# Kernel tuning notes

Hardware: AMD Instinct MI355X
Metric: run time of the kernel (lower is better)

## Reference

```python
"""Hybrid autoregressive decoder trunk: DEPTH post-norm (DeepNorm) layers.

Layer i uses token mixer (i mod 2) alone:
  even layers: short gated convolution mixer  y = W_out(B * conv3(C * h)),  [B|C|h] = x W_in
  odd layers : gated DeltaNet linear attention (one combined q/k/v/z/beta/a projection,
               causal width-4 depthwise conv + SiLU on q/k/v, L2-normalised q/k,
               per-head data-dependent decay, chunked delta rule, gated RMSNorm, W_out)
Every layer is followed by a dense SwiGLU channel mixer. Each sub-layer is applied as
  x <- LayerNorm(alpha * x + f(x)),  alpha = (2*DEPTH)^(1/4).

Input : x (BATCH, SEQ, D_MODEL) float32 plus per-layer parameters (stacked per mixer type).
Output: (BATCH, SEQ, D_MODEL).
"""
import jax
import jax.numpy as jnp
from jax import lax
import numpy as np

D_MODEL = 2048
BATCH = 2
SEQ = 8192
DEPTH = 4

N_MIXERS = 2
SC_KERNEL = 3
DN_HEAD_DIM = 128
DN_KEY_HEADS = D_MODEL // DN_HEAD_DIM
DN_VALUE_HEADS = 2 * DN_KEY_HEADS
DN_KEY_DIM = DN_KEY_HEADS * DN_HEAD_DIM
DN_VALUE_DIM = DN_VALUE_HEADS * DN_HEAD_DIM
DN_QKV_DIM = 2 * DN_KEY_DIM + DN_VALUE_DIM
DN_PROJ_DIM = DN_QKV_DIM + DN_VALUE_DIM + 2 * DN_VALUE_HEADS
DN_CONV_KERNEL = 4
DN_CHUNK = 64
FFN_HIDDEN = -(-8 * D_MODEL // (3 * 256)) * 256
DEEPNORM_ALPHA = (2 * DEPTH) ** 0.25
DEEPNORM_BETA = (8 * DEPTH) ** -0.25
LN_EPS = 1e-5
RMS_EPS = 1e-6
N_SC_LAYERS = (DEPTH + 1) // 2
N_DN_LAYERS = DEPTH // 2


def layer_norm(x, gain, bias):
    xf = x.astype(jnp.float32)
    mu = jnp.mean(xf, -1, keepdims=True)
    var = jnp.mean(jnp.square(xf - mu), -1, keepdims=True)
    return ((xf - mu) * lax.rsqrt(var + LN_EPS) * gain + bias).astype(x.dtype)


def l2_normalize(t):
    return t * lax.rsqrt(jnp.sum(t * t, -1, keepdims=True) + RMS_EPS)


def causal_depthwise_conv(u, w):
    k = w.shape[0]
    s = u.shape[1]
    u_pad = jnp.pad(u, ((0, 0), (k - 1, 0), (0, 0)))
    out = u_pad[:, 0:s] * w[0]
    for j in range(1, k):
        out = out + u_pad[:, j:j + s] * w[j]
    return out


def short_conv_mixer(x, w_in, conv_w, w_out):
    proj = x @ w_in
    gate_b = proj[..., :D_MODEL]
    gate_c = proj[..., D_MODEL:2 * D_MODEL]
    h = proj[..., 2 * D_MODEL:]
    y = causal_depthwise_conv(gate_c * h, conv_w)
    return (gate_b * y) @ w_out


def chunk_gated_delta_rule(q, k, v, beta, g):
    b, s, h, dk = q.shape
    dv = v.shape[-1]
    c = DN_CHUNK
    n = s // c

    def blocks(t):
        return t.reshape(b, n, c, h, -1).transpose(0, 3, 1, 2, 4)

    q, k, v = blocks(q), blocks(k), blocks(v)
    beta = blocks(beta[..., None])[..., 0]
    g = lax.cumsum(blocks(g[..., None])[..., 0], axis=3)
    causal = jnp.tril(jnp.ones((c, c), dtype=bool))
    strict = jnp.tril(jnp.ones((c, c), dtype=bool), -1)
    decay = jnp.exp(jnp.where(causal, g[..., :, None] - g[..., None, :], -jnp.inf))
    k_beta = k * beta[..., None]
    v_beta = v * beta[..., None]
    a_kk = jnp.where(strict, jnp.einsum('bhncd,bhnmd->bhncm', k_beta, k) * decay, 0.0) + jnp.eye(c, dtype=q.dtype)
    rhs = jnp.concatenate([v_beta, k_beta * jnp.exp(g)[..., None]], axis=-1)
    sol = lax.linalg.triangular_solve(a_kk, rhs, left_side=True, lower=True)
    u = sol[..., :dv]
    w = sol[..., dv:]
    a_qk = jnp.einsum('bhncd,bhnmd->bhncm', q, k) * decay
    q_dec = q * jnp.exp(g)[..., None]
    k_tail = k * jnp.exp(g[..., -1:] - g)[..., None]
    chunk_decay = jnp.exp(g[..., -1])

    def step(state, inp):
        qd, kt, uc, wc, aqk, cd = inp
        v_new = uc - jnp.einsum('bhck,bhkv->bhcv', wc, state)
        o = jnp.einsum('bhck,bhkv->bhcv', qd, state) + jnp.einsum('bhcm,bhmv->bhcv', aqk, v_new)
        state = state * cd[..., None, None] + jnp.einsum('bhck,bhcv->bhkv', kt, v_new)
        return state, o

    xs = (jnp.moveaxis(q_dec, 2, 0), jnp.moveaxis(k_tail, 2, 0), jnp.moveaxis(u, 2, 0),
          jnp.moveaxis(w, 2, 0), jnp.moveaxis(a_qk, 2, 0), jnp.moveaxis(chunk_decay, 2, 0))
    _, o = lax.scan(step, jnp.zeros((b, h, dk, dv), q.dtype), xs)
    return o.transpose(1, 0, 3, 2, 4).reshape(b, s, h, dv)


def gated_deltanet(x, w_in, conv_w, a_log, dt_bias, norm_w, w_out):
    b, s, _ = x.shape
    proj = x @ w_in
    o1 = DN_QKV_DIM
    o2 = o1 + DN_VALUE_DIM
    o3 = o2 + DN_VALUE_HEADS
    qkv = proj[..., :o1]
    z = proj[..., o1:o2]
    beta_raw = proj[..., o2:o3]
    a_raw = proj[..., o3:]
    qkv = jax.nn.silu(causal_depthwise_conv(qkv, conv_w)).astype(jnp.float32)
    q = qkv[..., :DN_KEY_DIM].reshape(b, s, DN_KEY_HEADS, DN_HEAD_DIM)
    k = qkv[..., DN_KEY_DIM:2 * DN_KEY_DIM].reshape(b, s, DN_KEY_HEADS, DN_HEAD_DIM)
    v = qkv[..., 2 * DN_KEY_DIM:].reshape(b, s, DN_VALUE_HEADS, DN_HEAD_DIM)
    rep = DN_VALUE_HEADS // DN_KEY_HEADS
    q = jnp.repeat(l2_normalize(q) * (DN_HEAD_DIM ** -0.5), rep, axis=2)
    k = jnp.repeat(l2_normalize(k), rep, axis=2)
    beta = jax.nn.sigmoid(beta_raw.astype(jnp.float32))
    g = -jnp.exp(a_log.astype(jnp.float32)) * jax.nn.softplus(
        a_raw.astype(jnp.float32) + dt_bias.astype(jnp.float32))
    o = chunk_gated_delta_rule(q, k, v, beta, g)
    o = o * lax.rsqrt(jnp.mean(jnp.square(o), -1, keepdims=True) + RMS_EPS) * norm_w.astype(jnp.float32)
    o = o * jax.nn.silu(z.astype(jnp.float32).reshape(b, s, DN_VALUE_HEADS, DN_HEAD_DIM))
    return o.reshape(b, s, DN_VALUE_DIM).astype(x.dtype) @ w_out


def swiglu(x, w_gate_up, w_down):
    gu = x @ w_gate_up
    return (jax.nn.silu(gu[..., :FFN_HIDDEN]) * gu[..., FFN_HIDDEN:]) @ w_down


def setup_inputs(seed: int = 0) -> dict:
    key = jax.random.key(seed)
    ks = jax.random.split(key, 16)

    def normal(k, shape, scale):
        return jax.random.normal(k, shape, jnp.float32) * scale

    dt = jnp.exp(jax.random.uniform(ks[7], (N_DN_LAYERS, DN_VALUE_HEADS), jnp.float32,
                                    np.log(1e-3), np.log(1e-1)))
    return {
        'x': normal(ks[0], (BATCH, SEQ, D_MODEL), 1.0),
        'sc_w_in': normal(ks[1], (N_SC_LAYERS, D_MODEL, 3 * D_MODEL), D_MODEL ** -0.5),
        'sc_conv_w': normal(ks[2], (N_SC_LAYERS, SC_KERNEL, D_MODEL), SC_KERNEL ** -0.5),
        'sc_w_out': normal(ks[3], (N_SC_LAYERS, D_MODEL, D_MODEL), DEEPNORM_BETA * D_MODEL ** -0.5),
        'dn_w_in': normal(ks[4], (N_DN_LAYERS, D_MODEL, DN_PROJ_DIM), D_MODEL ** -0.5),
        'dn_conv_w': normal(ks[5], (N_DN_LAYERS, DN_CONV_KERNEL, DN_QKV_DIM), DN_CONV_KERNEL ** -0.5),
        'dn_a_log': jnp.log(jax.random.uniform(ks[6], (N_DN_LAYERS, DN_VALUE_HEADS), jnp.float32, 1.0, 16.0)),
        'dn_dt_bias': dt + jnp.log(-jnp.expm1(-dt)),
        'dn_norm_w': 1.0 + normal(ks[8], (N_DN_LAYERS, DN_HEAD_DIM), 0.01),
        'dn_w_out': normal(ks[9], (N_DN_LAYERS, DN_VALUE_DIM, D_MODEL), DEEPNORM_BETA * DN_VALUE_DIM ** -0.5),
        'ffn_w_gate_up': normal(ks[10], (DEPTH, D_MODEL, 2 * FFN_HIDDEN), D_MODEL ** -0.5),
        'ffn_w_down': normal(ks[11], (DEPTH, FFN_HIDDEN, D_MODEL), DEEPNORM_BETA * FFN_HIDDEN ** -0.5),
        'ln_gain': 1.0 + normal(ks[12], (DEPTH, 2, D_MODEL), 0.02),
        'ln_bias': normal(ks[13], (DEPTH, 2, D_MODEL), 0.02),
    }


def reference(x, sc_w_in, sc_conv_w, sc_w_out, dn_w_in, dn_conv_w, dn_a_log, dn_dt_bias,
              dn_norm_w, dn_w_out, ffn_w_gate_up, ffn_w_down, ln_gain, ln_bias):
    for i in range(DEPTH):
        j = i // N_MIXERS
        if i % N_MIXERS == 0:
            h = short_conv_mixer(x, sc_w_in[j], sc_conv_w[j], sc_w_out[j])
        else:
            h = gated_deltanet(x, dn_w_in[j], dn_conv_w[j], dn_a_log[j], dn_dt_bias[j],
                               dn_norm_w[j], dn_w_out[j])
        x = layer_norm(DEEPNORM_ALPHA * x + h, ln_gain[i, 0], ln_bias[i, 0])
        x = layer_norm(DEEPNORM_ALPHA * x + swiglu(x, ffn_w_gate_up[i], ffn_w_down[i]),
                       ln_gain[i, 1], ln_bias[i, 1])
    return x
```

## Files before the change

### kernel.hip

```cpp
#include <hip/hip_runtime.h>
#include <cstdio>
#include <cstdint>
namespace pg8 {
#define PG8_LAS __attribute__((address_space(3)))
typedef unsigned short bf16_t;
typedef short bf16x8 __attribute__((ext_vector_type(8)));
typedef float f32x4 __attribute__((ext_vector_type(4)));
typedef unsigned u32x4 __attribute__((ext_vector_type(4)));
constexpr int BM = 256, BK = 64, HALF = 128, HTB = HALF * BK * 2  , STAGE_BYTES = 8 * HTB, NXCD = 8, WGM = 8;

__host__ __device__ __forceinline__ int lds_byte(int r, int c) { const int st = (r >> 4) * 2 + (c >> 5), rr = r & 15, cc = c & 31, ob = rr * 64 + cc * 2; return st * 1024 + (ob ^ (((ob >> 9) & 1) << 5)); }
__host__ __device__ __forceinline__ void stage_rc(int b, int& R, int& C) { const int st = b / 1024, sb = b % 1024, swz = sb ^ (((sb >> 9) & 1) << 5); R = (st >> 1) * 16 + swz / 64; C = (st & 1) * 32 + (swz % 64) / 2; }
__host__ __device__ __forceinline__ int perm32(int rho) { const int n = rho >> 4, i = rho & 15; return 8 * (i >> 2) + 4 * n + (i & 3); }

struct Unit { int pm, pn; };
struct Gemm { const bf16_t* A; const bf16_t* Bt; int M, N, K; };

struct StaticOrder {
    int nM, nN, nwg, G, c;
    __host__ __device__ void init(int M, int N, int G_, int c_) { nM = M / BM; nN = N / BM; nwg = nM * nN; G = G_; c = c_; }
    __host__ __device__ bool next(int i, Unit& u) const {
        const long L = (long)i * G + c; if (L >= nwg) return false;
        int wgid = (int)L; { const int q = nwg / NXCD, r = nwg % NXCD, xcd = wgid % NXCD, off = wgid / NXCD; wgid = (xcd < r ? xcd * (q + 1) : r * (q + 1) + (xcd - r) * q) + off; }
        const int nig = WGM * nN, gid = wgid / nig, fm = gid * WGM, gsz = (nM - fm) < WGM ? (nM - fm) : WGM;
// ... 203 lines not shown

constexpr size_t MiB = 1u << 20;
constexpr size_t WS_CTL = 0, CTL_ZERO_BYTES = 1 * MiB;
constexpr size_t WS_W_SCIN = 1 * MiB;
constexpr size_t WS_W_SCOUT = WS_W_SCIN + 48 * MiB;
constexpr size_t WS_W_DNIN = WS_W_SCOUT + 16 * MiB;
constexpr size_t WS_W_BA = WS_W_DNIN + 96 * MiB;
constexpr size_t WS_W_DNOUT = WS_W_BA + 1 * MiB;
constexpr size_t WS_W_GU = WS_W_DNOUT + 32 * MiB;
constexpr size_t WS_W_DOWN = WS_W_GU + 176 * MiB;
constexpr size_t WS_XB = WS_W_DOWN + 88 * MiB;
constexpr size_t WS_BIGA = WS_XB + 64 * MiB;
constexpr size_t WS_QKV = WS_BIGA, WS_Z = WS_BIGA + 256 * MiB, WS_O = WS_BIGA;
constexpr size_t WS_GB = WS_BIGA, WS_CU = WS_BIGA + 64 * MiB, WS_A2 = WS_BIGA + 128 * MiB, WS_HID = WS_BIGA;
constexpr size_t WS_BIGB = WS_BIGA + 384 * MiB;
constexpr size_t WS_QC = WS_BIGB, WS_KC = WS_BIGB + 64 * MiB, WS_VC = WS_BIGB + 128 * MiB, WS_A3 = WS_BIGB + 256 * MiB, WS_H1 = WS_BIGB;
constexpr size_t WS_BA = WS_BIGB + 384 * MiB;
constexpr size_t WS_BETA = WS_BA + 4 * MiB, WS_DEC = WS_BETA + 2 * MiB;
constexpr size_t WS_GL = WS_DEC + 2 * MiB;
constexpr size_t WS_KF = WS_GL + 2 * MiB;
constexpr size_t WS_SC = WS_KF + 64 * MiB;
constexpr size_t WS_END = WS_SC + 8 * MiB;
constexpr size_t WS_WF = WS_BIGA, WS_UF = WS_BIGA + 128 * MiB, WS_QF = WS_BIGB + 256 * MiB, WS_AQKF = WS_BIGB + 320 * MiB;
constexpr size_t WS_O2 = WS_BIGB;
static_assert(WS_END <= (size_t)1476395008ull, "d_ws map exceeds the guaranteed workspace");
constexpr int CW_BAR = 4096;

constexpr int RING_OFF = 0, RING_BYTES = 131072;
constexpr int LDSCTL_OFF = RING_BYTES, MISC_OFF = LDSCTL_OFF + 320, PTAB_OFF = LDSCTL_OFF + 1024;
constexpr int LDS_BYTES = 147456;

#define GAS __attribute__((address_space(1)))
#define LAS __attribute__((address_space(3)))
typedef unsigned short bf16;
typedef unsigned v4u __attribute__((ext_vector_type(4)));
typedef unsigned v2u __attribute__((ext_vector_type(2)));
typedef float f32x4 __attribute__((ext_vector_type(4)));
typedef float f32x16 __attribute__((ext_vector_type(16)));
typedef short bf16x8 __attribute__((ext_vector_type(8)));
typedef GAS unsigned gu32;
#define RLX_AGENT __ATOMIC_RELAXED, __HIP_MEMORY_SCOPE_AGENT
#define LDS_WAIT() asm volatile("s_waitcnt lgkmcnt(0)" ::: "memory")
#define VM_WAIT() asm volatile("s_waitcnt vmcnt(0)" ::: "memory")
__device__ __forceinline__ unsigned pk2(float lo, float hi) { return pg8::cvt_pk_bf16(lo, hi); }
__device__ __forceinline__ float bf_lo(unsigned w) { return __uint_as_float(w << 16); }
__device__ __forceinline__ float bf_hi(unsigned w) { return __uint_as_float(w & 0xffff0000u); }
__device__ __forceinline__ float silu_f(float v) { return v * __builtin_amdgcn_rcpf(1.0f + __expf(-v)); }
// ... 294 lines not shown
            float pred = (S[0] * k0.x + S[1] * k0.y) + (S[2] * k0.z + S[3] * k0.w) + (S[4] * k1.x + S[5] * k1.y) + (S[6] * k1.z + S[7] * k1.w);
            pred = rowsum16(pred);
            const float delta = bt * (vt - at * pred);
            S[0] = at * S[0] + k0.x * delta; S[1] = at * S[1] + k0.y * delta; S[2] = at * S[2] + k0.z * delta; S[3] = at * S[3] + k0.w * delta;
            S[4] = at * S[4] + k1.x * delta; S[5] = at * S[5] + k1.y * delta; S[6] = at * S[6] + k1.z * delta; S[7] = at * S[7] + k1.w * delta;
            float o = (S[0] * q0.x + S[1] * q0.y) + (S[2] * q0.z + S[3] * q0.w) + (S[4] * q1.x + S[5] * q1.y) + (S[6] * q1.z + S[7] * q1.w);
            o = rowsum16(o);
            if (p == 0) ob[tt * 32 + vl] = o;
        }
        __syncthreads();
        if (tid < 256) { const int orow = tid >> 3, oc = (tid & 7) * 4; const f32x4 v = *(const LAS f32x4*)(ob + orow * 32 + oc);
            *(GAS f32x4*)(O + (row0 + (size_t)c * CT + orow) * VDIM + hv * HD + vq * 32 + oc) = v; }
    }
    __syncthreads();
}


constexpr int PL_Q = 0, PL_KT = 16384, PL_K = 32768, PL_V = 49152, PL_A = 81920, PL_SM = 114688, PL_WST = 0;
__device__ __forceinline__ int rm_addr(int row, int col) { return row * 256 + (((col >> 3) ^ (row & 15)) << 4) + (col & 7) * 2; }
__device__ __forceinline__ int kt_addr(int d, int c) { return d * 128 + (((c >> 2) ^ (d & 15)) << 3) + (c & 3) * 2; }
__device__ __forceinline__ int rowof(int rho, int h) { return (rho & 3) + 8 * (rho >> 2) + 4 * h; }
__device__ __forceinline__ unsigned short bf1(float v) { return (unsigned short)(pk2(v, v) & 0xffffu); }

__device__ __forceinline__ void dn_prep_item(const bf16* QC, const bf16* KC, const bf16* VC, const float* BETA, const float* GL, bf16* Wf, bf16* Qf, bf16* Kf, bf16* AQKf, bf16* Uf, float* SC,
                                             LAS unsigned char* lds, int item, int tid, int wave, int lane) {
    asm volatile("" : "+v"(tid), "+v"(lane));
    const int chunk = item & 127, bk = item >> 7, hk = bk & 15, b = bk >> 4;
    const size_t tok0 = (size_t)b * SEQ + (size_t)chunk * 64;
    const size_t ki = (size_t)item;
    const int r = lane & 31, h = lane >> 5;
    LAS float* betl = (LAS float*)(lds + PL_SM);
    LAS float* gcl_ = (LAS float*)(lds + PL_SM + 512);
    LAS float* facl = (LAS float*)(lds + PL_SM + 1024);
#pragma unroll
    for (int e = 0; e < 2; ++e) { const int id = tid + 512 * e, row = id >> 4, p = id & 15;
        const v4u qv = *(const GAS v4u*)(QC + (tok0 + row) * KDIM + hk * HD + p * 8);
        const v4u kv = *(const GAS v4u*)(KC + (tok0 + row) * KDIM + hk * HD + p * 8);
        *(LAS v4u*)(lds + PL_Q + rm_addr(row, p * 8)) = qv;
        *(LAS v4u*)(lds + PL_K + rm_addr(row, p * 8)) = kv;
        const unsigned kw[4] = {kv.x, kv.y, kv.z, kv.w};
#pragma unroll
        for (int e2 = 0; e2 < 8; ++e2) *(LAS unsigned short*)(lds + PL_KT + kt_addr(p * 8 + e2, row)) = (unsigned short)((kw[e2 >> 1] >> ((e2 & 1) * 16)) & 0xffffu); }
#pragma unroll
    for (int e = 0; e < 4; ++e) { const int id = tid + 512 * e, row = id >> 5, p = id & 31;
        const v4u vv = *(const GAS v4u*)(VC + (tok0 + row) * VDIM + hk * 2 * HD + p * 8);
        *(LAS v4u*)(lds + PL_V + (p >> 4) * 16384 + row * 256 + (p & 15) * 16) = vv; }
    if (wave < 2) { const int hv = 2 * hk + wave; const size_t gi = (tok0 + lane) * HV + hv; const float bt = BETA[gi]; float gc = GL[gi];
#pragma unroll
        for (int o = 1; o < 64; o <<= 1) { const float t = __shfl_up(gc, o); if (lane >= o) gc += t; }
        const float gl = __shfl(gc, 63);
        betl[wave * 64 + lane] = bt; gcl_[wave * 64 + lane] = gc; const float eg = __expf(gc);
        facl[(wave * 2 + 0) * 64 + lane] = bt; facl[(wave * 2 + 1) * 64 + lane] = bt * eg;
        float* sc = SC + ((size_t)(b * HV + hv) * 128 + chunk) * 256;
        sc[lane] = eg; sc[64 + lane] = __expf(gl - gc); if (lane == 0) sc[128] = __expf(gl); }
    LDS_WAIT(); __syncthreads();
    {   f32x16 acc = {};
        if (wave < 4) { const int tc = wave >> 1, tm = wave & 1;
#pragma unroll
            for (int ks = 0; ks < 8; ++ks) { const bf16x8 a = *(const LAS bf16x8*)(lds + PL_K + rm_addr(32 * tc + r, 16 * ks + 8 * h)), bb = *(const LAS bf16x8*)(lds + PL_K + rm_addr(32 * tm + r, 16 * ks + 8 * h));
                acc = __builtin_amdgcn_mfma_f32_32x32x16_bf16(a, bb, acc, 0, 0, 0); }
#pragma unroll
            for (int hvl = 0; hvl < 2; ++hvl) { const int m = 32 * tm + r; const float gm = gcl_[hvl * 64 + m];
#pragma unroll
                for (int rho = 0; rho < 16; ++rho) { const int c = 32 * tc + rowof(rho, h); const float e = __expf(fminf(gcl_[hvl * 64 + c] - gm, 0.f));
                    const float val = (c > m) ? betl[hvl * 64 + c] * acc[rho] * e : 0.f;
                    *(LAS float*)(lds + PL_A + hvl * 16384 + (c * 64 + m) * 4) = val; } }
        } else { const int tm = (wave - 4) >> 1, tcp = (wave - 4) & 1;
#pragma unroll
            for (int ks = 0; ks < 8; ++ks) { const bf16x8 a = *(const LAS bf16x8*)(lds + PL_K + rm_addr(32 * tm + r, 16 * ks + 8 * h)), bb = *(const LAS bf16x8*)(lds + PL_Q + rm_addr(32 * tcp + r, 16 * ks + 8 * h));
                acc = __builtin_amdgcn_mfma_f32_32x32x16_bf16(a, bb, acc, 0, 0, 0); }
// ... 26 lines not shown
            const float rv = __uint_as_float((unsigned)(*(const LAS unsigned short*)(lds + sa)) << 16), fv = fc[i];
            if (i + 1 < 64) {
#pragma unroll
                for (int c = 0; c < (i + 1 + 3) / 4; ++c) ar[(i + 1) & 1][c] = *(const LAS f32x4*)(Am + (i + 1) * 64 + 4 * c); }
            __builtin_amdgcn_sched_barrier(0);
            float acc = fv * rv, acc1 = 0.f, acc2 = 0.f, acc3 = 0.f;
#pragma unroll
            for (int j0 = 0; j0 < i; j0 += 4) { const f32x4 a = ar[i & 1][j0 >> 2];
                acc -= a.x * X[j0]; if (j0 + 1 < i) acc1 -= a.y * X[j0 + 1]; if (j0 + 2 < i) acc2 -= a.z * X[j0 + 2]; if (j0 + 3 < i) acc3 -= a.w * X[j0 + 3]; }
            X[i] = (acc + acc1) + (acc2 + acc3);
            __builtin_amdgcn_sched_barrier(0); }
        const size_t ci = (size_t)(b * HV + 2 * hk + hvl) * 128 + chunk;
        if (!isw) { const int jd = col >> 5, dl = col & 31;
#pragma unroll
            for (int t = 0; t < 2; ++t)
#pragma unroll
                for (int hh = 0; hh < 2; ++hh) { v4u w0, w1;
                    w0.x = pk2(X[32 * t + rowof(0, hh)], X[32 * t + rowof(1, hh)]); w0.y = pk2(X[32 * t + rowof(2, hh)], X[32 * t + rowof(3, hh)]); w0.z = pk2(X[32 * t + rowof(4, hh)], X[32 * t + rowof(5, hh)]); w0.w = pk2(X[32 * t + rowof(6, hh)], X[32 * t + rowof(7, hh)]);
                    w1.x = pk2(X[32 * t + rowof(8, hh)], X[32 * t + rowof(9, hh)]); w1.y = pk2(X[32 * t + rowof(10, hh)], X[32 * t + rowof(11, hh)]); w1.z = pk2(X[32 * t + rowof(12, hh)], X[32 * t + rowof(13, hh)]); w1.w = pk2(X[32 * t + rowof(14, hh)], X[32 * t + rowof(15, hh)]);
                    bf16* dst = Uf + ci * 8192 + (size_t)(((jd * 2 + t) * 64 + hh * 32 + dl) * 16);
                    *(GAS v4u*)dst = w0; *(GAS v4u*)(dst + 8) = w1; }
        } else {
#pragma unroll
            for (int i = 0; i < 64; ++i) *(LAS unsigned short*)(lds + PL_WST + hvl * 16384 + rm_addr(i, col)) = bf1(X[i]);
        }
    }
    LDS_WAIT(); __syncthreads();
#pragma unroll
    for (int e = 0; e < 4; ++e) { const int idx = wave * 4 + e, hvl = idx >> 4, f = idx & 15, t = f >> 3, i = (f >> 1) & 3, s = f & 1, row = 32 * t + r, col0 = 32 * i + 16 * s + 4 * h;
        const v2u lo = *(const LAS v2u*)(lds + PL_WST + hvl * 16384 + rm_addr(row, col0)), hi = *(const LAS v2u*)(lds + PL_WST + hvl * 16384 + rm_addr(row, col0 + 8));
        *(GAS v4u*)(Wf + ((size_t)(b * HV + 2 * hk + hvl) * 128 + chunk) * 8192 + f * 512 + lane * 8) = (v4u){lo.x, lo.y, hi.x, hi.y}; }
    LDS_WAIT(); __syncthreads();
}

__device__ __forceinline__ void dn_scan_phase(const bf16* Wf, const bf16* Qf, const bf16* Kf, const bf16* AQKf, const bf16* Uf, const float* SC, float* O, LAS unsigned char* lds, int unit, int wave, int lane) {
    constexpr int BUFB = 58368, NST = SEQ / 64;
    const int bh = unit >> 2, jd = unit & 3, b = bh >> 5, hv = bh & 31, hk = hv >> 1;
    const size_t ci0 = (size_t)(b * HV + hv) * 128, ki0 = (size_t)(b * HK + hk) * 128;
    const int r = lane & 31, h = lane >> 5;
    if (wave > 0) {
        const bf16* src; size_t stride;
        if (wave <= 2) { src = Wf + ci0 * 8192 + (wave - 1) * 4096; stride = 8192; }
        else if (wave <= 4) { src = Qf + ki0 * 8192 + (wave - 3) * 4096; stride = 8192; }
        else if (wave <= 6) { src = Kf + ki0 * 8192 + (wave - 5) * 4096; stride = 8192; }
        else { src = AQKf + ci0 * 4096; stride = 4096; }
        src += lane * 8;
        const float* ssrc = SC + ci0 * 256 + lane * 4;
// ... 2 lines not shown
#define LD_SET(R, Rs, st) do { const bf16* sp_ = src + (size_t)(st) * stride; _Pragma("unroll") for (int e = 0; e < 8; ++e) R[e] = *(const GAS v4u*)(sp_ + e * 512); if (wave == 1) Rs = *(const GAS f32x4*)(ssrc + (size_t)(st) * 256); } while (0)
#define ST_SET(R, Rs, st) do { LAS unsigned char* bp_ = lds + ((st) & 1) * BUFB; _Pragma("unroll") for (int e = 0; e < 8; ++e) *(LAS v4u*)(bp_ + dofs + e * 1024) = R[e]; if (wave == 1) *(LAS f32x4*)(bp_ + 57344 + lane * 16) = Rs; } while (0)
        LD_SET(RA, RsA, 0); ST_SET(RA, RsA, 0);
        LD_SET(RA, RsA, 1); LD_SET(RB, RsB, 2);
        for (int n = 0; n < NST; n += 2) {
            LDS_WAIT(); __builtin_amdgcn_s_barrier(); asm volatile("" ::: "memory");
            if (n + 1 < NST) ST_SET(RA, RsA, n + 1);
            if (n + 3 < NST) LD_SET(RA, RsA, n + 3);
            LDS_WAIT(); __builtin_amdgcn_s_barrier(); asm volatile("" ::: "memory");
            if (n + 2 < NST) ST_SET(RB, RsB, n + 2);
            if (n + 4 < NST) LD_SET(RB, RsB, n + 4);
        }
#undef LD_SET
#undef ST_SET
    } else {
        f32x16 S0 = {}, S1 = {}, S2 = {}, S3 = {};
        const bf16* usrc = Uf + ci0 * 8192 + (size_t)((jd * 2) * 64 + lane) * 16;
        v4u un[4];
        un[0] = *(const GAS v4u*)usrc; un[1] = *(const GAS v4u*)(usrc + 8); un[2] = *(const GAS v4u*)(usrc + 1024); un[3] = *(const GAS v4u*)(usrc + 1032);
        GAS float* obase = (GAS float*)(O + ((size_t)b * SEQ) * VDIM + hv * HD + jd * 32 + r);
#define MF(a, bq, c) __builtin_amdgcn_mfma_f32_32x32x16_bf16(a, bq, c, 0, 0, 0)
#define FRAG(off) (*(const LAS bf16x8*)(bp + (off) + lane * 16))
#define PK8(V, s) __builtin_bit_cast(bf16x8, (v4u){pk2(V[8 * (s) + 0], V[8 * (s) + 1]), pk2(V[8 * (s) + 2], V[8 * (s) + 3]), pk2(V[8 * (s) + 4], V[8 * (s) + 5]), pk2(V[8 * (s) + 6], V[8 * (s) + 7])})
        for (int n = 0; n < NST; ++n) {
            LDS_WAIT(); __builtin_amdgcn_s_barrier(); asm volatile("" ::: "memory");
            const LAS unsigned char* bp = lds + (n & 1) * BUFB;
            const v4u u0 = un[0], u1 = un[1], u2 = un[2], u3 = un[3];
            if (n + 1 < NST) { const bf16* up = usrc + (size_t)(n + 1) * 8192; un[0] = *(const GAS v4u*)up; un[1] = *(const GAS v4u*)(up + 8); un[2] = *(const GAS v4u*)(up + 1024); un[3] = *(const GAS v4u*)(up + 1032); }
            const bf16x8 Sb00 = PK8(S0, 0), Sb01 = PK8(S0, 1), Sb10 = PK8(S1, 0), Sb11 = PK8(S1, 1), Sb20 = PK8(S2, 0), Sb21 = PK8(S2, 1), Sb30 = PK8(S3, 0), Sb31 = PK8(S3, 1);
            f32x16 P0 = {}, P1 = {};
            P0 = MF(FRAG(0 * 1024), Sb00, P0); P1 = MF(FRAG(8 * 1024), Sb00, P1);
            P0 = MF(FRAG(1 * 1024), Sb01, P0); P1 = MF(FRAG(9 * 1024), Sb01, P1);
            P0 = MF(FRAG(2 * 1024), Sb10, P0); P1 = MF(FRAG(10 * 1024), Sb10, P1);
            P0 = MF(FRAG(3 * 1024), Sb11, P0); P1 = MF(FRAG(11 * 1024), Sb11, P1);
            P0 = MF(FRAG(4 * 1024), Sb20, P0); P1 = MF(FRAG(12 * 1024), Sb20, P1);
            P0 = MF(FRAG(5 * 1024), Sb21, P0); P1 = MF(FRAG(13 * 1024), Sb21, P1);
            P0 = MF(FRAG(6 * 1024), Sb30, P0); P1 = MF(FRAG(14 * 1024), Sb30, P1);
            P0 = MF(FRAG(7 * 1024), Sb31, P0); P1 = MF(FRAG(15 * 1024), Sb31, P1);
            float V0[16], V1[16], E0[16], E1[16];
            { float uu[8]; unpack8(u0, uu);
#pragma unroll
              for (int e = 0; e < 8; ++e) V0[e] = uu[e] - P0[e];
              unpack8(u1, uu);
#pragma unroll
              for (int e = 0; e < 8; ++e) V0[8 + e] = uu[e] - P0[8 + e];
              unpack8(u2, uu);
#pragma unroll
              for (int e = 0; e < 8; ++e) V1[e] = uu[e] - P1[e];
              unpack8(u3, uu);
#pragma unroll
              for (int e = 0; e < 8; ++e) V1[8 + e] = uu[e] - P1[8 + e]; }
            const LAS float* scl = (const LAS float*)(bp + 57344);
#pragma unroll
            for (int g = 0; g < 4; ++g) { const f32x4 k0 = *(const LAS f32x4*)(scl + 64 + 8 * g + 4 * h), k1 = *(const LAS f32x4*)(scl + 64 + 32 + 8 * g + 4 * h);
                E0[4 * g + 0] = V0[4 * g + 0] * k0.x; E0[4 * g + 1] = V0[4 * g + 1] * k0.y; E0[4 * g + 2] = V0[4 * g + 2] * k0.z; E0[4 * g + 3] = V0[4 * g + 3] * k0.w;
                E1[4 * g + 0] = V1[4 * g + 0] * k1.x; E1[4 * g + 1] = V1[4 * g + 1] * k1.y; E1[4 * g + 2] = V1[4 * g + 2] * k1.z; E1[4 * g + 3] = V1[4 * g + 3] * k1.w; }
            const bf16x8 Vb00 = PK8(V0, 0), Vb01 = PK8(V0, 1), Vb10 = PK8(V1, 0), Vb11 = PK8(V1, 1);
            const bf16x8 Ve00 = PK8(E0, 0), Ve01 = PK8(E0, 1), Ve10 = PK8(E1, 0), Ve11 = PK8(E1, 1);
            const size_t orow = (size_t)n * 64;
#pragma unroll
            for (int tp = 0; tp < 2; ++tp) {
                f32x16 oa = {};
                oa = MF(FRAG(16384 + (tp * 8 + 0) * 1024), Sb00, oa); oa = MF(FRAG(16384 + (tp * 8 + 1) * 1024), Sb01, oa);
                oa = MF(FRAG(16384 + (tp * 8 + 2) * 1024), Sb10, oa); oa = MF(FRAG(16384 + (tp * 8 + 3) * 1024), Sb11, oa);
                oa = MF(FRAG(16384 + (tp * 8 + 4) * 1024), Sb20, oa); oa = MF(FRAG(16384 + (tp * 8 + 5) * 1024), Sb21, oa);
                oa = MF(FRAG(16384 + (tp * 8 + 6) * 1024), Sb30, oa); oa = MF(FRAG(16384 + (tp * 8 + 7) * 1024), Sb31, oa);
#pragma unroll
                for (int g = 0; g < 4; ++g) { const f32x4 e4 = *(const LAS f32x4*)(scl + 32 * tp + 8 * g + 4 * h);
                    oa[4 * g + 0] *= e4.x; oa[4 * g + 1] *= e4.y; oa[4 * g + 2] *= e4.z; oa[4 * g + 3] *= e4.w; }
                oa = MF(FRAG(49152 + (tp * 4 + 0) * 1024), Vb00, oa); oa = MF(FRAG(49152 + (tp * 4 + 1) * 1024), Vb01, oa);
                if (tp == 1) { oa = MF(FRAG(49152 + (tp * 4 + 2) * 1024), Vb10, oa); oa = MF(FRAG(49152 + (tp * 4 + 3) * 1024), Vb11, oa); }
#pragma unroll
                for (int rho = 0; rho < 16; ++rho) obase[(orow + 32 * tp + rowof(rho, h)) * VDIM] = oa[rho];
            }
            const float cd = scl[128];
            S0 = S0 * cd; S1 = S1 * cd; S2 = S2 * cd; S3 = S3 * cd;
            S0 = MF(FRAG(32768 + 0 * 1024), Ve00, S0); S0 = MF(FRAG(32768 + 1 * 1024), Ve01, S0); S0 = MF(FRAG(32768 + 2 * 1024), Ve10, S0); S0 = MF(FRAG(32768 + 3 * 1024), Ve11, S0);
            S1 = MF(FRAG(32768 + 4 * 1024), Ve00, S1); S1 = MF(FRAG(32768 + 5 * 1024), Ve01, S1); S1 = MF(FRAG(32768 + 6 * 1024), Ve10, S1); S1 = MF(FRAG(32768 + 7 * 1024), Ve11, S1);
            S2 = MF(FRAG(32768 + 8 * 1024), Ve00, S2); S2 = MF(FRAG(32768 + 9 * 1024), Ve01, S2); S2 = MF(FRAG(32768 + 10 * 1024), Ve10, S2); S2 = MF(FRAG(32768 + 11 * 1024), Ve11, S2);
            S3 = MF(FRAG(32768 + 12 * 1024), Ve00, S3); S3 = MF(FRAG(32768 + 13 * 1024), Ve01, S3); S3 = MF(FRAG(32768 + 14 * 1024), Ve10, S3); S3 = MF(FRAG(32768 + 15 * 1024), Ve11, S3);
        }
#undef MF
#undef FRAG
#undef PK8
    }
    LDS_WAIT(); __syncthreads();
}

__device__ __forceinline__ void dn_gnorm_phase(const float* O, const bf16* Z, const float* nw, bf16* A3, int gw, int NGW, int lane) {
    constexpr int NCG = VDIM / 512, NITEMS = M * NCG;
    float wv[8];
    { const f32x4 a = *(const GAS f32x4*)(nw + (lane & 15) * 8), b = *(const GAS f32x4*)(nw + (lane & 15) * 8 + 4); wv[0] = a.x; wv[1] = a.y; wv[2] = a.z; wv[3] = a.w; wv[4] = b.x; wv[5] = b.y; wv[6] = b.z; wv[7] = b.w; }
#pragma unroll 4
    for (int it = gw; it < NITEMS; it += NGW) {
        const int cgp = it % NCG, row = it / NCG, c0 = cgp * 512 + lane * 8;
        const f32x4 a = *(const GAS f32x4*)(O + (size_t)row * VDIM + c0), b = *(const GAS f32x4*)(O + (size_t)row * VDIM + c0 + 4);
        float z[8]; unpack8(*(const GAS v4u*)(Z + (size_t)row * VDIM + c0), z);
        float o[8] = {a.x, a.y, a.z, a.w, b.x, b.y, b.z, b.w};
        float ss = 0.f;
#pragma unroll
        for (int e = 0; e < 8; ++e) ss += o[e] * o[e];
        ss = sum16(ss);
        const float rs = 1.f / sqrtf(ss * (1.f / HD) + RMS_EPS);
#pragma unroll
// ... 59 lines not shown
            SEAM(pb + 1);
            if (IN(pb + 2)) REPS(3) {
                LOCAL_IDS;
                pg8::Gemm g{(const bf16*)(ws + WS_A2), (const bf16*)(ws + WS_W_SCOUT) + (size_t)j * DM * DM, M, DM, DM}; pg8::StaticOrder S; S.init(M, DM, G, bx);
                pg8::EpiStore2 E{(bf16*)(ws + WS_H1), DM, (bf16*)(ws + WS_H1), DM, 1 << 30};
                pg8::gemm_phase<pg8::EpiStore2, pg8::StaticOrder, PG8_ALIGN, PG8_SP2>(lds + RING_OFF, g, S, E);
            }
            SEAM(pb + 2);
            if (IN(pb + 3)) { LOCAL_IDS; ln_phase((L == 0) ? PIN(0) : (const float*)POUT, (const bf16*)(ws + WS_H1), PIN(12) + (size_t)(L * 2) * DM, PIN(13) + (size_t)(L * 2) * DM, POUT, (bf16*)(ws + WS_XB), gw, NGW, lane); }
            SEAM(pb + 3);
            fb = pb + 4;
        } else {
            if (IN(pb + 0)) REPS(5) {
                LOCAL_IDS;
                pg8::Gemm g{(const bf16*)(ws + WS_XB), (const bf16*)(ws + WS_W_DNIN) + (size_t)j * DNP_MAIN * DM, M, DNP_MAIN, DM}; pg8::StaticOrder S; S.init(M, DNP_MAIN, G, bx);
                pg8::EpiStore2 E{(bf16*)(ws + WS_QKV), QKV, (bf16*)(ws + WS_Z), VDIM, QKV};
                pg8::gemm_phase<pg8::EpiStore2, pg8::StaticOrder, PG8_ALIGN, PG8_SP2>(lds + RING_OFF, g, S, E);
            }
            if (IN(pb + 0)) {
                LOCAL_IDS;
                for (int u = bx; u < M / 64; u += G) ba_phase((const bf16*)(ws + WS_XB), (const bf16*)(ws + WS_W_BA) + (size_t)j * 64 * DM, (float*)(ws + WS_BA), lds, u, wave, lane);
            }
            SEAM(pb + 0);
            if (IN(pb + 1)) REPS(6) { LOCAL_IDS; dn_pre_phase((const bf16*)(ws + WS_QKV), PIN(5) + (size_t)j * 4 * QKV, (bf16*)(ws + WS_QC), (bf16*)(ws + WS_KC), (bf16*)(ws + WS_VC), (const float*)(ws + WS_BA), PIN(6) + j * HV, PIN(7) + j * HV,
                                                       (float*)(ws + WS_BETA), (float*)(ws + WS_DEC), (float*)(ws + WS_GL), gw, NGW, lane, gt, NGT); }
            SEAM(pb + 1);
#if DN_CHUNKED
            if (IN(pb + 2)) REPS(7) { LOCAL_IDS; for (int it = vcu; it < BATCH * HK * (SEQ / 64); it += G)
                dn_prep_item((const bf16*)(ws + WS_QC), (const bf16*)(ws + WS_KC), (const bf16*)(ws + WS_VC), (const float*)(ws + WS_BETA), (const float*)(ws + WS_GL),
                             (bf16*)(ws + WS_WF), (bf16*)(ws + WS_QF), (bf16*)(ws + WS_KF), (bf16*)(ws + WS_AQKF), (bf16*)(ws + WS_UF), (float*)(ws + WS_SC), lds, it, tid, wave, lane); }
            SEAM(pb + 2);
            if (IN(pb + 3)) REPS(12) { LOCAL_IDS; for (int u = vcu; u < BATCH * HV * 4; u += G)
                dn_scan_phase((const bf16*)(ws + WS_WF), (const bf16*)(ws + WS_QF), (const bf16*)(ws + WS_KF), (const bf16*)(ws + WS_AQKF), (const bf16*)(ws + WS_UF), (const float*)(ws + WS_SC), (float*)(ws + WS_O2), lds, u, wave, lane); }
            SEAM(pb + 3);
            if (IN(pb + 4)) REPS(8) { LOCAL_IDS; dn_gnorm_phase((const float*)(ws + WS_O2), (const bf16*)(ws + WS_Z), PIN(8) + j * HD, (bf16*)(ws + WS_A3), gw, NGW, lane); }
#else
            if (IN(pb + 2)) REPS(7) { LOCAL_IDS; for (int u = vcu; u < BATCH * HV * 4; u += G) dn_naive_phase((const bf16*)(ws + WS_QC), (const bf16*)(ws + WS_KC), (const bf16*)(ws + WS_VC), (const float*)(ws + WS_BETA), (const float*)(ws + WS_DEC), (float*)(ws + WS_O), lds, u, tid); }
            SEAM(pb + 2);
            SEAM(pb + 3);
            if (IN(pb + 4)) REPS(8) { LOCAL_IDS; dn_gnorm_phase((const float*)(ws + WS_O), (const bf16*)(ws + WS_Z), PIN(8) + j * HD, (bf16*)(ws + WS_A3), gw, NGW, lane); }
#endif
            SEAM(pb + 4);
            if (IN(pb + 5)) REPS(9) {
                LOCAL_IDS;
                pg8::Gemm g{(const bf16*)(ws + WS_A3), (const bf16*)(ws + WS_W_DNOUT) + (size_t)j * DM * VDIM, M, DM, VDIM}; pg8::StaticOrder S; S.init(M, DM, G, bx);
                pg8::EpiStore2 E{(bf16*)(ws + WS_H1), DM, (bf16*)(ws + WS_H1), DM, 1 << 30};
                pg8::gemm_phase<pg8::EpiStore2, pg8::StaticOrder, PG8_ALIGN, PG8_SP2>(lds + RING_OFF, g, S, E);
            }
            SEAM(pb + 5);
            if (IN(pb + 6)) { LOCAL_IDS; ln_phase((const float*)POUT, (const bf16*)(ws + WS_H1), PIN(12) + (size_t)(L * 2) * DM, PIN(13) + (size_t)(L * 2) * DM, POUT, (bf16*)(ws + WS_XB), gw, NGW, lane); }
            SEAM(pb + 6);
            fb = pb + 7;
        }
        if (IN(fb + 0)) REPS(10) {
            LOCAL_IDS;
            pg8::Gemm g{(const bf16*)(ws + WS_XB), (const bf16*)(ws + WS_W_GU) + (size_t)L * 2 * FF * DM, M, 2 * FF, DM}; pg8::StaticOrder S; S.init(M, 2 * FF, G, bx);
            pg8::EpiGate<1> E{(bf16*)(ws + WS_HID), FF, (bf16*)(ws + WS_HID), FF, 0};
            pg8::gemm_phase<pg8::EpiGate<1>, pg8::StaticOrder, PG8_ALIGN, PG8_SP2>(lds + RING_OFF, g, S, E);
        }
// ... 40 lines not shown
```

Before: 9.292 ms.

## Fuse DeltaNet conv/SiLU/L2-norm/gate prep into chunk prep and software-pipeline scan MFMAs

Removes the separate dn_pre phase and its grid seam. The chunk prep item now reads the raw QKV projection directly and computes the width-4 causal conv, SiLU, L2 normalisation, q scaling, beta sigmoid and softplus decay in place, which avoids writing and re-reading the QC/KC/VC/BETA/GL intermediates. The scan loop is restructured with explicit sched barriers and double-buffered LDS fragment reads interleaved with the MFMAs. It negates the stored W so that U minus WS becomes an MFMA accumulation seeded with U. The conv halo rows are reloaded per 8-row run, adding some redundant global reads, and the output buffer is now aliased to WS_O with new WF2/UF2 workspace slots.

```diff
diff --git a/kernel.hip b/kernel.hip
--- a/kernel.hip
+++ b/kernel.hip
@@ -249,7 +249,7 @@
 constexpr size_t WS_SC = WS_KF + 64 * MiB;
 constexpr size_t WS_END = WS_SC + 8 * MiB;
 constexpr size_t WS_WF = WS_BIGA, WS_UF = WS_BIGA + 128 * MiB, WS_QF = WS_BIGB + 256 * MiB, WS_AQKF = WS_BIGB + 320 * MiB;
-constexpr size_t WS_O2 = WS_BIGB;
+constexpr size_t WS_WF2 = WS_BIGB, WS_UF2 = WS_BIGB + 128 * MiB;
 static_assert(WS_END <= (size_t)1476395008ull, "d_ws map exceeds the guaranteed workspace");
 constexpr int CW_BAR = 4096;
 
@@ -590,7 +590,7 @@
 __device__ __forceinline__ int rowof(int rho, int h) { return (rho & 3) + 8 * (rho >> 2) + 4 * h; }
 __device__ __forceinline__ unsigned short bf1(float v) { return (unsigned short)(pk2(v, v) & 0xffffu); }
 
-__device__ __forceinline__ void dn_prep_item(const bf16* QC, const bf16* KC, const bf16* VC, const float* BETA, const float* GL, bf16* Wf, bf16* Qf, bf16* Kf, bf16* AQKf, bf16* Uf, float* SC,
+__device__ __forceinline__ void dn_prep_item(const bf16* QKVr, const float* cw  , const float* BA, const float* a_log, const float* dt_bias, bf16* Wf, bf16* Qf, bf16* Kf, bf16* AQKf, bf16* Uf, float* SC,
                                              LAS unsigned char* lds, int item, int tid, int wave, int lane) {
     asm volatile("" : "+v"(tid), "+v"(lane));
     const int chunk = item & 127, bk = item >> 7, hk = bk & 15, b = bk >> 4;
@@ -600,20 +600,47 @@
     LAS float* betl = (LAS float*)(lds + PL_SM);
     LAS float* gcl_ = (LAS float*)(lds + PL_SM + 512);
     LAS float* facl = (LAS float*)(lds + PL_SM + 1024);
-#pragma unroll
-    for (int e = 0; e < 2; ++e) { const int id = tid + 512 * e, row = id >> 4, p = id & 15;
-        const v4u qv = *(const GAS v4u*)(QC + (tok0 + row) * KDIM + hk * HD + p * 8);
-        const v4u kv = *(const GAS v4u*)(KC + (tok0 + row) * KDIM + hk * HD + p * 8);
-        *(LAS v4u*)(lds + PL_Q + rm_addr(row, p * 8)) = qv;
-        *(LAS v4u*)(lds + PL_K + rm_addr(row, p * 8)) = kv;
-        const unsigned kw[4] = {kv.x, kv.y, kv.z, kv.w};
-#pragma unroll
-        for (int e2 = 0; e2 < 8; ++e2) *(LAS unsigned short*)(lds + PL_KT + kt_addr(p * 8 + e2, row)) = (unsigned short)((kw[e2 >> 1] >> ((e2 & 1) * 16)) & 0xffffu); }
-#pragma unroll
-    for (int e = 0; e < 4; ++e) { const int id = tid + 512 * e, row = id >> 5, p = id & 31;
-        const v4u vv = *(const GAS v4u*)(VC + (tok0 + row) * VDIM + hk * 2 * HD + p * 8);
-        *(LAS v4u*)(lds + PL_V + (p >> 4) * 16384 + row * 256 + (p & 15) * 16) = vv; }
-    if (wave < 2) { const int hv = 2 * hk + wave; const size_t gi = (tok0 + lane) * HV + hv; const float bt = BETA[gi]; float gc = GL[gi];
+    {   int c0, run, kind;
+        if (tid < 256) { const int tq = tid & 127; kind = tid >> 7; run = tq >> 4; c0 = kind * KDIM + hk * HD + (tq & 15) * 8; }
+        else { const int tv = tid - 256; kind = 2; run = tv >> 5; c0 = 2 * KDIM + hk * 2 * HD + (tv & 31) * 8; }
+        const int lc = (kind == 2) ? (tid & 31) * 8 : (tid & 15) * 8;
+        float w[4][8];
+#pragma unroll
+        for (int j = 0; j < 4; ++j)
+#pragma unroll
+            for (int e = 0; e < 8; e += 4) { const f32x4 a = *(const GAS f32x4*)(cw + (size_t)j * QKV + c0 + e); w[j][e] = a.x; w[j][e + 1] = a.y; w[j][e + 2] = a.z; w[j][e + 3] = a.w; }
+        const size_t rr0 = tok0 + run * 8;
+        const bool first = (chunk == 0) && (run == 0);
+        v4u rowv[11];
+#pragma unroll
+        for (int q = 0; q < 11; ++q) rowv[q] = (first && q < 3) ? (v4u){0u, 0u, 0u, 0u} : *(const GAS v4u*)(QKVr + (rr0 + q - 3) * QKV + c0);
+        float h3[8], h2[8], h1[8];
+        unpack8(rowv[0], h3); unpack8(rowv[1], h2); unpack8(rowv[2], h1);
+        const float qs = (kind == 0) ? 0.08838834764831845f : 1.0f;
+#pragma unroll
+        for (int q = 0; q < 8; ++q) {
+            float u0[8], o[8]; float ss = 0.f;
+            unpack8(rowv[3 + q], u0);
+#pragma unroll
+            for (int e = 0; e < 8; ++e) { const float c = w[0][e] * h3[e] + w[1][e] * h2[e] + w[2][e] * h1[e] + w[3][e] * u0[e]; o[e] = silu_f(c); ss += o[e] * o[e]; h3[e] = h2[e]; h2[e] = h1[e]; h1[e] = u0[e]; }
+            ss = sum16(ss);
+            const float sc = (kind == 2) ? 1.0f : qs / sqrtf(ss + RMS_EPS);
+#pragma unroll
+            for (int e = 0; e < 8; ++e) o[e] *= sc;
+            const v4u pv = pack8(o); const int row = run * 8 + q;
+            if (kind == 0) *(LAS v4u*)(lds + PL_Q + rm_addr(row, lc)) = pv;
+            else if (kind == 1) { *(LAS v4u*)(lds + PL_K + rm_addr(row, lc)) = pv;
+                const unsigned kw[4] = {pv.x, pv.y, pv.z, pv.w};
+#pragma unroll
+                for (int e2 = 0; e2 < 8; ++e2) *(LAS unsigned short*)(lds + PL_KT + kt_addr(lc + e2, row)) = (unsigned short)((kw[e2 >> 1] >> ((e2 & 1) * 16)) & 0xffffu); }
+            else *(LAS v4u*)(lds + PL_V + (lc >> 7) * 16384 + row * 256 + (lc & 127) * 2) = pv;
+        }
+    }
+    if (wave < 2) { const int hv = 2 * hk + wave; const size_t tk = tok0 + lane;
+        const float br = BA[tk * 64 + hv], ar = BA[tk * 64 + HV + hv];
+        const float xx = ar + dt_bias[hv];
+        const float sp = fmaxf(xx, 0.f) + log1pf(__expf(-fabsf(xx)));
+        const float bt = 1.f / (1.f + __expf(-br)); float gc = -__expf(a_log[hv]) * sp;
 #pragma unroll
         for (int o = 1; o < 64; o <<= 1) { const float t = __shfl_up(gc, o); if (lane >= o) gc += t; }
         const float gl = __shfl(gc, 63);
@@ -686,7 +713,7 @@
                     *(GAS v4u*)dst = w0; *(GAS v4u*)(dst + 8) = w1; }
         } else {
 #pragma unroll
-            for (int i = 0; i < 64; ++i) *(LAS unsigned short*)(lds + PL_WST + hvl * 16384 + rm_addr(i, col)) = bf1(X[i]);
+            for (int i = 0; i < 64; ++i) *(LAS unsigned short*)(lds + PL_WST + hvl * 16384 + rm_addr(i, col)) = bf1(-X[i]);
         }
     }
     LDS_WAIT(); __syncthreads();
@@ -735,64 +762,107 @@
 #define MF(a, bq, c) __builtin_amdgcn_mfma_f32_32x32x16_bf16(a, bq, c, 0, 0, 0)
 #define FRAG(off) (*(const LAS bf16x8*)(bp + (off) + lane * 16))
 #define PK8(V, s) __builtin_bit_cast(bf16x8, (v4u){pk2(V[8 * (s) + 0], V[8 * (s) + 1]), pk2(V[8 * (s) + 2], V[8 * (s) + 3]), pk2(V[8 * (s) + 4], V[8 * (s) + 5]), pk2(V[8 * (s) + 6], V[8 * (s) + 7])})
+#define SBAR() __builtin_amdgcn_sched_barrier(0)
+#define RD4(D, o0, o1, o2, o3) do { D[0] = FRAG(o0); D[1] = FRAG(o1); D[2] = FRAG(o2); D[3] = FRAG(o3); } while (0)
+#define WF(f) ((f) * 1024)
+#define QF(f) (16384 + (f) * 1024)
+#define KF(f) (32768 + (f) * 1024)
+#define AF(f) (49152 + (f) * 1024)
         for (int n = 0; n < NST; ++n) {
             LDS_WAIT(); __builtin_amdgcn_s_barrier(); asm volatile("" ::: "memory");
             const LAS unsigned char* bp = lds + (n & 1) * BUFB;
-            const v4u u0 = un[0], u1 = un[1], u2 = un[2], u3 = un[3];
+            const LAS float* scl = (const LAS float*)(bp + 57344);
+            bf16x8 X[4], Y[4];
+            RD4(X, WF(0), WF(1), WF(2), WF(3));
+            f32x16 P0, P1;
+            { float uu[8]; unpack8(un[0], uu);
+#pragma unroll
+              for (int e = 0; e < 8; ++e) P0[e] = uu[e];
+              unpack8(un[1], uu);
+#pragma unroll
+              for (int e = 0; e < 8; ++e) P0[8 + e] = uu[e];
+              unpack8(un[2], uu);
+#pragma unroll
+              for (int e = 0; e < 8; ++e) P1[e] = uu[e];
+              unpack8(un[3], uu);
+#pragma unroll
+              for (int e = 0; e < 8; ++e) P1[8 + e] = uu[e]; }
             if (n + 1 < NST) { const bf16* up = usrc + (size_t)(n + 1) * 8192; un[0] = *(const GAS v4u*)up; un[1] = *(const GAS v4u*)(up + 8); un[2] = *(const GAS v4u*)(up + 1024); un[3] = *(const GAS v4u*)(up + 1032); }
             const bf16x8 Sb00 = PK8(S0, 0), Sb01 = PK8(S0, 1), Sb10 = PK8(S1, 0), Sb11 = PK8(S1, 1), Sb20 = PK8(S2, 0), Sb21 = PK8(S2, 1), Sb30 = PK8(S3, 0), Sb31 = PK8(S3, 1);
-            f32x16 P0 = {}, P1 = {};
-            P0 = MF(FRAG(0 * 1024), Sb00, P0); P1 = MF(FRAG(8 * 1024), Sb00, P1);
-            P0 = MF(FRAG(1 * 1024), Sb01, P0); P1 = MF(FRAG(9 * 1024), Sb01, P1);
-            P0 = MF(FRAG(2 * 1024), Sb10, P0); P1 = MF(FRAG(10 * 1024), Sb10, P1);
-            P0 = MF(FRAG(3 * 1024), Sb11, P0); P1 = MF(FRAG(11 * 1024), Sb11, P1);
-            P0 = MF(FRAG(4 * 1024), Sb20, P0); P1 = MF(FRAG(12 * 1024), Sb20, P1);
-            P0 = MF(FRAG(5 * 1024), Sb21, P0); P1 = MF(FRAG(13 * 1024), Sb21, P1);
-            P0 = MF(FRAG(6 * 1024), Sb30, P0); P1 = MF(FRAG(14 * 1024), Sb30, P1);
-            P0 = MF(FRAG(7 * 1024), Sb31, P0); P1 = MF(FRAG(15 * 1024), Sb31, P1);
-            float V0[16], V1[16], E0[16], E1[16];
-            { float uu[8]; unpack8(u0, uu);
-#pragma unroll
-              for (int e = 0; e < 8; ++e) V0[e] = uu[e] - P0[e];
-              unpack8(u1, uu);
-#pragma unroll
-              for (int e = 0; e < 8; ++e) V0[8 + e] = uu[e] - P0[8 + e];
-              unpack8(u2, uu);
-#pragma unroll
-              for (int e = 0; e < 8; ++e) V1[e] = uu[e] - P1[e];
-              unpack8(u3, uu);
-#pragma unroll
-              for (int e = 0; e < 8; ++e) V1[8 + e] = uu[e] - P1[8 + e]; }
-            const LAS float* scl = (const LAS float*)(bp + 57344);
-#pragma unroll
-            for (int g = 0; g < 4; ++g) { const f32x4 k0 = *(const LAS f32x4*)(scl + 64 + 8 * g + 4 * h), k1 = *(const LAS f32x4*)(scl + 64 + 32 + 8 * g + 4 * h);
-                E0[4 * g + 0] = V0[4 * g + 0] * k0.x; E0[4 * g + 1] = V0[4 * g + 1] * k0.y; E0[4 * g + 2] = V0[4 * g + 2] * k0.z; E0[4 * g + 3] = V0[4 * g + 3] * k0.w;
-                E1[4 * g + 0] = V1[4 * g + 0] * k1.x; E1[4 * g + 1] = V1[4 * g + 1] * k1.y; E1[4 * g + 2] = V1[4 * g + 2] * k1.z; E1[4 * g + 3] = V1[4 * g + 3] * k1.w; }
-            const bf16x8 Vb00 = PK8(V0, 0), Vb01 = PK8(V0, 1), Vb10 = PK8(V1, 0), Vb11 = PK8(V1, 1);
-            const bf16x8 Ve00 = PK8(E0, 0), Ve01 = PK8(E0, 1), Ve10 = PK8(E1, 0), Ve11 = PK8(E1, 1);
-            const size_t orow = (size_t)n * 64;
-#pragma unroll
-            for (int tp = 0; tp < 2; ++tp) {
-                f32x16 oa = {};
-                oa = MF(FRAG(16384 + (tp * 8 + 0) * 1024), Sb00, oa); oa = MF(FRAG(16384 + (tp * 8 + 1) * 1024), Sb01, oa);
-                oa = MF(FRAG(16384 + (tp * 8 + 2) * 1024), Sb10, oa); oa = MF(FRAG(16384 + (tp * 8 + 3) * 1024), Sb11, oa);
-                oa = MF(FRAG(16384 + (tp * 8 + 4) * 1024), Sb20, oa); oa = MF(FRAG(16384 + (tp * 8 + 5) * 1024), Sb21, oa);
-                oa = MF(FRAG(16384 + (tp * 8 + 6) * 1024), Sb30, oa); oa = MF(FRAG(16384 + (tp * 8 + 7) * 1024), Sb31, oa);
-#pragma unroll
-                for (int g = 0; g < 4; ++g) { const f32x4 e4 = *(const LAS f32x4*)(scl + 32 * tp + 8 * g + 4 * h);
-                    oa[4 * g + 0] *= e4.x; oa[4 * g + 1] *= e4.y; oa[4 * g + 2] *= e4.z; oa[4 * g + 3] *= e4.w; }
-                oa = MF(FRAG(49152 + (tp * 4 + 0) * 1024), Vb00, oa); oa = MF(FRAG(49152 + (tp * 4 + 1) * 1024), Vb01, oa);
-                if (tp == 1) { oa = MF(FRAG(49152 + (tp * 4 + 2) * 1024), Vb10, oa); oa = MF(FRAG(49152 + (tp * 4 + 3) * 1024), Vb11, oa); }
-#pragma unroll
-                for (int rho = 0; rho < 16; ++rho) obase[(orow + 32 * tp + rowof(rho, h)) * VDIM] = oa[rho];
-            }
+            SBAR();
+            RD4(Y, WF(4), WF(5), WF(6), WF(7));
+            P0 = MF(X[0], Sb00, P0); P0 = MF(X[1], Sb01, P0); P0 = MF(X[2], Sb10, P0); P0 = MF(X[3], Sb11, P0);
+            SBAR();
+            RD4(X, WF(8), WF(9), WF(10), WF(11));
+            P0 = MF(Y[0], Sb20, P0); P0 = MF(Y[1], Sb21, P0); P0 = MF(Y[2], Sb30, P0); P0 = MF(Y[3], Sb31, P0);
+            SBAR();
+            RD4(Y, WF(12), WF(13), WF(14), WF(15));
+            P1 = MF(X[0], Sb00, P1); P1 = MF(X[1], Sb01, P1); P1 = MF(X[2], Sb10, P1); P1 = MF(X[3], Sb11, P1);
+            SBAR();
+            RD4(X, QF(0), QF(1), QF(2), QF(3));
+            P1 = MF(Y[0], Sb20, P1); P1 = MF(Y[1], Sb21, P1); P1 = MF(Y[2], Sb30, P1); P1 = MF(Y[3], Sb31, P1);
+            bf16x8 Vb00, Vb01, Ve00, Ve01, Vb10, Vb11, Ve10, Ve11;
+            { float E[16];
+#pragma unroll
+              for (int g = 0; g < 4; ++g) { const f32x4 k0 = *(const LAS f32x4*)(scl + 64 + 8 * g + 4 * h);
+                  E[4 * g + 0] = P0[4 * g + 0] * k0.x; E[4 * g + 1] = P0[4 * g + 1] * k0.y; E[4 * g + 2] = P0[4 * g + 2] * k0.z; E[4 * g + 3] = P0[4 * g + 3] * k0.w; }
+              Vb00 = PK8(P0, 0); Vb01 = PK8(P0, 1); Ve00 = PK8(E, 0); Ve01 = PK8(E, 1); }
+            SBAR();
+            RD4(Y, QF(4), QF(5), QF(6), QF(7));
+            f32x16 oa0 = {}, oa1 = {};
+            oa0 = MF(X[0], Sb00, oa0); oa0 = MF(X[1], Sb01, oa0); oa0 = MF(X[2], Sb10, oa0); oa0 = MF(X[3], Sb11, oa0);
+            { float E[16];
+#pragma unroll
+              for (int g = 0; g < 4; ++g) { const f32x4 k1 = *(const LAS f32x4*)(scl + 64 + 32 + 8 * g + 4 * h);
+                  E[4 * g + 0] = P1[4 * g + 0] * k1.x; E[4 * g + 1] = P1[4 * g + 1] * k1.y; E[4 * g + 2] = P1[4 * g + 2] * k1.z; E[4 * g + 3] = P1[4 * g + 3] * k1.w; }
+              Vb10 = PK8(P1, 0); Vb11 = PK8(P1, 1); Ve10 = PK8(E, 0); Ve11 = PK8(E, 1); }
+            SBAR();
+            RD4(X, QF(8), QF(9), QF(10), QF(11));
+            oa0 = MF(Y[0], Sb20, oa0); oa0 = MF(Y[1], Sb21, oa0); oa0 = MF(Y[2], Sb30, oa0); oa0 = MF(Y[3], Sb31, oa0);
+            SBAR();
+            RD4(Y, QF(12), QF(13), QF(14), QF(15));
+            oa1 = MF(X[0], Sb00, oa1); oa1 = MF(X[1], Sb01, oa1); oa1 = MF(X[2], Sb10, oa1); oa1 = MF(X[3], Sb11, oa1);
+            SBAR();
+            RD4(X, AF(0), AF(1), AF(4), AF(5));
+            oa1 = MF(Y[0], Sb20, oa1); oa1 = MF(Y[1], Sb21, oa1); oa1 = MF(Y[2], Sb30, oa1); oa1 = MF(Y[3], Sb31, oa1);
+            SBAR();
+            bf16x8 Z[2]; Z[0] = FRAG(AF(6)); Z[1] = FRAG(AF(7));
+#pragma unroll
+            for (int g = 0; g < 4; ++g) { const f32x4 e0 = *(const LAS f32x4*)(scl + 8 * g + 4 * h), e1 = *(const LAS f32x4*)(scl + 32 + 8 * g + 4 * h);
+                oa0[4 * g + 0] *= e0.x; oa0[4 * g + 1] *= e0.y; oa0[4 * g + 2] *= e0.z; oa0[4 * g + 3] *= e0.w;
+                oa1[4 * g + 0] *= e1.x; oa1[4 * g + 1] *= e1.y; oa1[4 * g + 2] *= e1.z; oa1[4 * g + 3] *= e1.w; }
+            oa0 = MF(X[0], Vb00, oa0); oa0 = MF(X[1], Vb01, oa0);
+            oa1 = MF(X[2], Vb00, oa1); oa1 = MF(X[3], Vb01, oa1);
             const float cd = scl[128];
             S0 = S0 * cd; S1 = S1 * cd; S2 = S2 * cd; S3 = S3 * cd;
-            S0 = MF(FRAG(32768 + 0 * 1024), Ve00, S0); S0 = MF(FRAG(32768 + 1 * 1024), Ve01, S0); S0 = MF(FRAG(32768 + 2 * 1024), Ve10, S0); S0 = MF(FRAG(32768 + 3 * 1024), Ve11, S0);
-            S1 = MF(FRAG(32768 + 4 * 1024), Ve00, S1); S1 = MF(FRAG(32768 + 5 * 1024), Ve01, S1); S1 = MF(FRAG(32768 + 6 * 1024), Ve10, S1); S1 = MF(FRAG(32768 + 7 * 1024), Ve11, S1);
-            S2 = MF(FRAG(32768 + 8 * 1024), Ve00, S2); S2 = MF(FRAG(32768 + 9 * 1024), Ve01, S2); S2 = MF(FRAG(32768 + 10 * 1024), Ve10, S2); S2 = MF(FRAG(32768 + 11 * 1024), Ve11, S2);
-            S3 = MF(FRAG(32768 + 12 * 1024), Ve00, S3); S3 = MF(FRAG(32768 + 13 * 1024), Ve01, S3); S3 = MF(FRAG(32768 + 14 * 1024), Ve10, S3); S3 = MF(FRAG(32768 + 15 * 1024), Ve11, S3);
-        }
+            SBAR();
+            RD4(X, KF(0), KF(1), KF(2), KF(3));
+            oa1 = MF(Z[0], Vb10, oa1); oa1 = MF(Z[1], Vb11, oa1);
+            { const size_t orow = (size_t)n * 64;
+#pragma unroll
+              for (int rho = 0; rho < 16; ++rho) obase[(orow + rowof(rho, h)) * VDIM] = oa0[rho]; }
+            SBAR();
+            RD4(Y, KF(4), KF(5), KF(6), KF(7));
+            S0 = MF(X[0], Ve00, S0); S0 = MF(X[1], Ve01, S0); S0 = MF(X[2], Ve10, S0); S0 = MF(X[3], Ve11, S0);
+            { const size_t orow = (size_t)n * 64 + 32;
+#pragma unroll
+              for (int rho = 0; rho < 16; ++rho) obase[(orow + rowof(rho, h)) * VDIM] = oa1[rho]; }
+            SBAR();
+            RD4(X, KF(8), KF(9), KF(10), KF(11));
+            S1 = MF(Y[0], Ve00, S1); S1 = MF(Y[1], Ve01, S1); S1 = MF(Y[2], Ve10, S1); S1 = MF(Y[3], Ve11, S1);
+            SBAR();
+            RD4(Y, KF(12), KF(13), KF(14), KF(15));
+            S2 = MF(X[0], Ve00, S2); S2 = MF(X[1], Ve01, S2); S2 = MF(X[2], Ve10, S2); S2 = MF(X[3], Ve11, S2);
+            SBAR();
+            S3 = MF(Y[0], Ve00, S3); S3 = MF(Y[1], Ve01, S3); S3 = MF(Y[2], Ve10, S3); S3 = MF(Y[3], Ve11, S3);
+            SBAR();
+        }
+#undef SBAR
+#undef RD4
+#undef WF
+#undef QF
+#undef KF
+#undef AF
 #undef MF
 #undef FRAG
 #undef PK8
@@ -898,19 +968,19 @@
                 for (int u = bx; u < M / 64; u += G) ba_phase((const bf16*)(ws + WS_XB), (const bf16*)(ws + WS_W_BA) + (size_t)j * 64 * DM, (float*)(ws + WS_BA), lds, u, wave, lane);
             }
             SEAM(pb + 0);
+#if DN_CHUNKED
+            if (IN(pb + 2)) REPS(7) { LOCAL_IDS; for (int it = vcu; it < BATCH * HK * (SEQ / 64); it += G)
+                dn_prep_item((const bf16*)(ws + WS_QKV), PIN(5) + (size_t)j * 4 * QKV, (const float*)(ws + WS_BA), PIN(6) + j * HV, PIN(7) + j * HV,
+                             (bf16*)(ws + WS_WF2), (bf16*)(ws + WS_QF), (bf16*)(ws + WS_KF), (bf16*)(ws + WS_AQKF), (bf16*)(ws + WS_UF2), (float*)(ws + WS_SC), lds, it, tid, wave, lane); }
+            SEAM(pb + 2);
+            if (IN(pb + 3)) REPS(12) { LOCAL_IDS; for (int u = vcu; u < BATCH * HV * 4; u += G)
+                dn_scan_phase((const bf16*)(ws + WS_WF2), (const bf16*)(ws + WS_QF), (const bf16*)(ws + WS_KF), (const bf16*)(ws + WS_AQKF), (const bf16*)(ws + WS_UF2), (const float*)(ws + WS_SC), (float*)(ws + WS_O), lds, u, wave, lane); }
+            SEAM(pb + 3);
+            if (IN(pb + 4)) REPS(8) { LOCAL_IDS; dn_gnorm_phase((const float*)(ws + WS_O), (const bf16*)(ws + WS_Z), PIN(8) + j * HD, (bf16*)(ws + WS_A3), gw, NGW, lane); }
+#else
             if (IN(pb + 1)) REPS(6) { LOCAL_IDS; dn_pre_phase((const bf16*)(ws + WS_QKV), PIN(5) + (size_t)j * 4 * QKV, (bf16*)(ws + WS_QC), (bf16*)(ws + WS_KC), (bf16*)(ws + WS_VC), (const float*)(ws + WS_BA), PIN(6) + j * HV, PIN(7) + j * HV,
                                                        (float*)(ws + WS_BETA), (float*)(ws + WS_DEC), (float*)(ws + WS_GL), gw, NGW, lane, gt, NGT); }
             SEAM(pb + 1);
-#if DN_CHUNKED
-            if (IN(pb + 2)) REPS(7) { LOCAL_IDS; for (int it = vcu; it < BATCH * HK * (SEQ / 64); it += G)
-                dn_prep_item((const bf16*)(ws + WS_QC), (const bf16*)(ws + WS_KC), (const bf16*)(ws + WS_VC), (const float*)(ws + WS_BETA), (const float*)(ws + WS_GL),
-                             (bf16*)(ws + WS_WF), (bf16*)(ws + WS_QF), (bf16*)(ws + WS_KF), (bf16*)(ws + WS_AQKF), (bf16*)(ws + WS_UF), (float*)(ws + WS_SC), lds, it, tid, wave, lane); }
-            SEAM(pb + 2);
-            if (IN(pb + 3)) REPS(12) { LOCAL_IDS; for (int u = vcu; u < BATCH * HV * 4; u += G)
-                dn_scan_phase((const bf16*)(ws + WS_WF), (const bf16*)(ws + WS_QF), (const bf16*)(ws + WS_KF), (const bf16*)(ws + WS_AQKF), (const bf16*)(ws + WS_UF), (const float*)(ws + WS_SC), (float*)(ws + WS_O2), lds, u, wave, lane); }
-            SEAM(pb + 3);
-            if (IN(pb + 4)) REPS(8) { LOCAL_IDS; dn_gnorm_phase((const float*)(ws + WS_O2), (const bf16*)(ws + WS_Z), PIN(8) + j * HD, (bf16*)(ws + WS_A3), gw, NGW, lane); }
-#else
             if (IN(pb + 2)) REPS(7) { LOCAL_IDS; for (int u = vcu; u < BATCH * HV * 4; u += G) dn_naive_phase((const bf16*)(ws + WS_QC), (const bf16*)(ws + WS_KC), (const bf16*)(ws + WS_VC), (const float*)(ws + WS_BETA), (const float*)(ws + WS_DEC), (float*)(ws + WS_O), lds, u, tid); }
             SEAM(pb + 2);
             SEAM(pb + 3);
```

New measurement: 8.875 ms. -4.5%, faster.
